# Kernel tuning notes

Measured on AMD Instinct MI355X. Metric: run time of the kernel, lower is better.

## Reference

```python
import math
import jax, jax.numpy as jnp
from jax import lax

D_MODEL = 1024
BATCH = 8
SEQ = 2048
DEPTH = 4

N_META = 16
N_MIXERS = 2
N_FOX = (DEPTH + 1) // 2
N_RWKV = DEPTH // 2
D_INNER = D_MODEL
FOX_HEAD_DIM = 64
FOX_HEADS = D_INNER // FOX_HEAD_DIM
Q_BLOCK = 128
FOX_IN = 4 * D_INNER + FOX_HEADS
RWKV_HEAD = 64
RWKV_HEADS = D_INNER // RWKV_HEAD
LORA_W = 64
LORA_A = 64
RWKV_IN = 4 * D_INNER + LORA_W + LORA_A
NORM_EPS = 1e-6
GN_EPS = 64e-5
DECAY_SCALE = math.exp(-0.5)


def _rmsnorm(x, g):
    xf = x.astype(jnp.float32)
    y = xf * lax.rsqrt(jnp.mean(xf * xf, axis=-1, keepdims=True) + NORM_EPS)
    return (y * g.astype(jnp.float32)).astype(x.dtype)


def _heads(t, n_heads, head_dim):
    B, L, _ = t.shape
    return t.reshape(B, L, n_heads, head_dim).transpose(0, 2, 1, 3)


def _fox_mixer(u, w_in, b_f, w_out):
    B, L, _ = u.shape
    p = u @ w_in
    q, k, v, gate, f_logit = jnp.split(p, [D_INNER, 2 * D_INNER, 3 * D_INNER, 4 * D_INNER], axis=-1)
    q = _heads(q, FOX_HEADS, FOX_HEAD_DIM) * (FOX_HEAD_DIM ** -0.5)
    k = _heads(k, FOX_HEADS, FOX_HEAD_DIM)
    v = _heads(v, FOX_HEADS, FOX_HEAD_DIM)
    log_f = jax.nn.log_sigmoid((f_logit + b_f).astype(jnp.float32))
    cum = jnp.cumsum(log_f, axis=1).transpose(0, 2, 1)
    outs = []
    for start in range(0, L, Q_BLOCK):
        stop = min(start + Q_BLOCK, L)
        logits = jnp.einsum('bhqd,bhkd->bhqk', q[:, :, start:stop], k[:, :, :stop]).astype(jnp.float32)
        logits = logits + cum[:, :, start:stop, None] - cum[:, :, None, :stop]
        causal = jnp.arange(stop)[None, :] <= jnp.arange(start, stop)[:, None]
        logits = jnp.where(causal, logits, -jnp.inf)
        prob = jax.nn.softmax(logits, axis=-1).astype(v.dtype)
        outs.append(jnp.einsum('bhqk,bhkd->bhqd', prob, v[:, :, :stop]))
    o = jnp.concatenate(outs, axis=2).transpose(0, 2, 1, 3).reshape(B, L, D_INNER)
    return (o * jax.nn.silu(gate)) @ w_out


def _wkv7_scan(r, decay, k, v, a_vec, b_vec):
    B, L, H, N = r.shape

    def step(S, inp):
        r_t, w_t, k_t, v_t, a_t, b_t = inp
        sa = jnp.einsum('bhvk,bhk->bhv', S, a_t)
        S = S * w_t[:, :, None, :] + sa[..., None] * b_t[:, :, None, :] + v_t[..., None] * k_t[:, :, None, :]
        return S, jnp.einsum('bhvk,bhk->bhv', S, r_t)

    seq = tuple(jnp.moveaxis(t, 1, 0) for t in (r, decay, k, v, a_vec, b_vec))
    S0 = jnp.zeros((B, H, N, N), jnp.float32)
    _, y = lax.scan(step, S0, seq)
    return jnp.moveaxis(y, 0, 1)


def _rwkv7_mixer(u, w_in, mu, w0, w_up, a0, a_up, k_k, k_a, r_k, ln_w, ln_b, w_out):
    B, L, _ = u.shape
    f32 = jnp.float32
    p = u @ w_in
    p_prev = jnp.pad(p, ((0, 0), (1, 0), (0, 0)))[:, :L]
    p = p + (p_prev - p) * mu
    r, k, v, gate, wd, ad = jnp.split(
        p, [D_INNER, 2 * D_INNER, 3 * D_INNER, 4 * D_INNER, 4 * D_INNER + LORA_W], axis=-1)
    w_log = (w0 + jnp.tanh(wd) @ w_up).astype(f32)
    decay = jnp.exp(-DECAY_SCALE * jax.nn.sigmoid(w_log))
    a = jax.nn.sigmoid((a0 + ad @ a_up).astype(f32))
    r = r.astype(f32)
    k = k.astype(f32)
    v = v.astype(f32)
    hs = lambda t: t.reshape(B, L, RWKV_HEADS, RWKV_HEAD)
    kk = hs(k * k_k.astype(f32))
    kk = kk / jnp.maximum(jnp.linalg.norm(kk, axis=-1, keepdims=True), 1e-12)
    k = k * (1.0 + (a - 1.0) * k_a.astype(f32))
    r_h, k_h, v_h = hs(r), hs(k), hs(v)
    y = _wkv7_scan(r_h, hs(decay), k_h, v_h, -kk, kk * hs(a))
    mean = jnp.mean(y, axis=-1, keepdims=True)
    var = jnp.mean(jnp.square(y - mean), axis=-1, keepdims=True)
    y = (y - mean) * lax.rsqrt(var + GN_EPS)
    y = y * ln_w.astype(f32).reshape(RWKV_HEADS, RWKV_HEAD) + ln_b.astype(f32).reshape(RWKV_HEADS, RWKV_HEAD)
    bonus = jnp.sum(r_h * k_h * r_k.astype(f32), axis=-1, keepdims=True) * v_h
    y = (y + bonus).reshape(B, L, D_INNER).astype(u.dtype)
    return (y * jax.nn.silu(gate)) @ w_out


def setup_inputs(seed: int = 0) -> dict:
    key = jax.random.key(seed)
    ks = jax.random.split(key, 20)
    f32 = jnp.float32
    D = D_MODEL
    nrm = lambda kk, shape, s: jax.random.normal(kk, shape, f32) * s
    return {
        'x': nrm(ks[0], (BATCH, SEQ, D), 1.0),
        'meta_tokens': nrm(ks[1], (N_META, D), 1.0),
        'norm_pre': 1.0 + nrm(ks[2], (DEPTH, D), 0.02),
        'norm_post': 1.0 + nrm(ks[3], (DEPTH, D), 0.02),
        'fox_w_in': nrm(ks[4], (N_FOX, D, FOX_IN), D ** -0.5),
        'fox_b_f': jax.random.uniform(ks[5], (N_FOX, FOX_HEADS), f32, 1.0, 5.0),
        'fox_w_out': nrm(ks[6], (N_FOX, D_INNER, D), D_INNER ** -0.5),
        'rwkv_w_in': nrm(ks[7], (N_RWKV, D, RWKV_IN), D ** -0.5),
        'rwkv_mu': jax.random.uniform(ks[8], (N_RWKV, RWKV_IN), f32, 0.0, 1.0),
        'rwkv_w0': -0.5 + nrm(ks[9], (N_RWKV, D_INNER), 0.5),
        'rwkv_w_up': nrm(ks[10], (N_RWKV, LORA_W, D_INNER), 0.5 * LORA_W ** -0.5),
        'rwkv_a0': nrm(ks[11], (N_RWKV, D_INNER), 0.1),
        'rwkv_a_up': nrm(ks[12], (N_RWKV, LORA_A, D_INNER), 0.5 * LORA_A ** -0.5),
        'rwkv_k_k': 0.85 + nrm(ks[13], (N_RWKV, D_INNER), 0.05),
        'rwkv_k_a': 1.0 + nrm(ks[14], (N_RWKV, D_INNER), 0.05),
        'rwkv_r_k': nrm(ks[15], (N_RWKV, RWKV_HEADS, RWKV_HEAD), 0.1),
        'rwkv_ln_w': 1.0 + nrm(ks[16], (N_RWKV, D_INNER), 0.02),
        'rwkv_ln_b': nrm(ks[17], (N_RWKV, D_INNER), 0.02),
        'rwkv_w_out': nrm(ks[18], (N_RWKV, D_INNER, D), D_INNER ** -0.5),
    }


def reference(x, meta_tokens, norm_pre, norm_post, fox_w_in, fox_b_f, fox_w_out,
              rwkv_w_in, rwkv_mu, rwkv_w0, rwkv_w_up, rwkv_a0, rwkv_a_up, rwkv_k_k,
              rwkv_k_a, rwkv_r_k, rwkv_ln_w, rwkv_ln_b, rwkv_w_out):
    B = x.shape[0]
    meta = jnp.broadcast_to(meta_tokens[None].astype(x.dtype), (B, N_META, D_MODEL))
    h = jnp.concatenate([meta, x], axis=1)
    for i in range(DEPTH):
        j = i // N_MIXERS
        u = _rmsnorm(h, norm_pre[i])
        if i % N_MIXERS == 0:
            m = _fox_mixer(u, fox_w_in[j], fox_b_f[j], fox_w_out[j])
        else:
            m = _rwkv7_mixer(u, rwkv_w_in[j], rwkv_mu[j], rwkv_w0[j], rwkv_w_up[j], rwkv_a0[j],
                             rwkv_a_up[j], rwkv_k_k[j], rwkv_k_a[j], rwkv_r_k[j], rwkv_ln_w[j],
                             rwkv_ln_b[j], rwkv_w_out[j])
        h = h + _rmsnorm(m, norm_post[i])
    return h[:, N_META:]
```

## Files before the change

kernel.hip:

```cpp
#include <hip/hip_runtime.h>
#include <hip/hip_cooperative_groups.h>
#include <cstdio>
#include <cstdint>
namespace cg = cooperative_groups;
__device__ __forceinline__ int opaque_tid() { int t = threadIdx.x; asm volatile("" : "+v"(t)); return t; }
__device__ __forceinline__ int opaque_bid() { int t = blockIdx.x; asm volatile("" : "+s"(t)); return t; }
__device__ __forceinline__ int opaque_grid() { int t = gridDim.x; asm volatile("" : "+s"(t)); return t; }
namespace pg8 {
#define PG8_LAS __attribute__((address_space(3)))
typedef unsigned short bf16_t;
typedef short bf16x8 __attribute__((ext_vector_type(8)));
typedef float f32x4 __attribute__((ext_vector_type(4)));
typedef unsigned u32x4 __attribute__((ext_vector_type(4)));
constexpr int BM = 256, BK = 64, HALF = 128, HTB = HALF * BK * 2  , STAGE_BYTES = 8 * HTB, NXCD = 8, WGM = 8;

__host__ __device__ __forceinline__ int lds_byte(int r, int c) { const int st = (r >> 4) * 2 + (c >> 5), rr = r & 15, cc = c & 31, ob = rr * 64 + cc * 2; return st * 1024 + (ob ^ (((ob >> 9) & 1) << 5)); }
__host__ __device__ __forceinline__ void stage_rc(int b, int& R, int& C) { const int st = b / 1024, sb = b % 1024, swz = sb ^ (((sb >> 9) & 1) << 5); R = (st >> 1) * 16 + swz / 64; C = (st & 1) * 32 + (swz % 64) / 2; }
__host__ __device__ __forceinline__ int perm32(int rho) { const int n = rho >> 4, i = rho & 15; return 8 * (i >> 2) + 4 * n + (i & 3); }

struct Unit { int pm, pn; };
struct Gemm { const bf16_t* A; const bf16_t* Bt; int M, N, K; };

struct StaticOrder {
    int nM, nN, nwg, G, c;
// ... 311 lines not shown
                for (int hd = 0; hd < 16; ++hd) { float s = 0.f;
#pragma unroll
                    for (int j = 0; j < 4; ++j) { const f32x4 w = *((const LAS f32x4*)(WfT + hd * 1024) + lane + 64 * j); s += (v[j][0] * w[0] + v[j][1] * w[1]) + (v[j][2] * w[2] + v[j][3] * w[3]); }
                    s = wave_sum(s); if (lane == hd) mine = s; }
                if (lane < 16) { const float xx = mine + bfv; const float lf = fminf(xx, 0.f) - log1pf(__expf(-fabsf(xx))); CUM[(size_t)m * 16 + lane] = lf * LOG2E; }
            }
        }
    }
}

__device__ __forceinline__ void phase_cumsum(const Params& p, LAS unsigned char* lds) {
    const int tid = opaque_tid(); LAS float* s = (LAS float*)lds;
    float* CUM = (float*)(p.ws + WS_CUM);
    for (int j = BID; j < 128; j += GRD) {
        const int b = j >> 4, hd = j & 15; float* base = CUM + (size_t)b * LP * 16 + hd;
        float v[5]; float tot = 0.f;
#pragma unroll
        for (int e = 0; e < 5; ++e) { const int t = tid * 5 + e; v[e] = (t < LP) ? base[(size_t)t * 16] : 0.f; tot += v[e]; }
        s[tid] = tot; __syncthreads();
        for (int off = 1; off < 512; off <<= 1) { const float a = (tid >= off) ? s[tid - off] : 0.f; __syncthreads(); s[tid] += a; __syncthreads(); }
        float run = s[tid] - tot;
#pragma unroll
        for (int e = 0; e < 5; ++e) { const int t = tid * 5 + e; run += v[e]; if (t < LP) base[(size_t)t * 16] = run; }
        __syncthreads();
    }
}

__device__ __forceinline__ void phase_attn(const Params& p, LAS unsigned char* lds) {
    const int tid = opaque_tid(), lane = tid & 63, wid = __builtin_amdgcn_readfirstlane(tid >> 6), r32 = lane & 31, hi = lane >> 5;
    LAS bf16_t* Ks = (LAS bf16_t*)lds;
    LAS bf16_t* Vt = Ks + 2 * 64 * 72;
    LAS float* cks = (LAS float*)(lds + 2 * 2 * 64 * 72 * 2);
    const bf16_t* P = (const bf16_t*)(p.ws + WS_C);
    const float* CUM = (const float*)(p.ws + WS_CUM);
    bf16_t* OG = (bf16_t*)(p.ws + WS_B);
    const int kr = tid >> 3, kc = tid & 7;
    for (int u = BID; u < 1152; u += GRD) {
        const int qb = 8 - u / 128, bh = u % 128, b = bh >> 4, h = bh & 15;
        const int q0 = qb * 256;
        int NT = (q0 + 256) / 64; if (NT > LP / 64) NT = LP / 64;
        const int qw0 = q0 + 32 * wid;
        const bool active = qw0 < LP;
        const int jmax = (qw0 + 31) >> 6;
        const size_t rowb = (size_t)b * LP;
        bf16x8 qr[4];
#pragma unroll
        for (int d0 = 0; d0 < 4; ++d0) qr[d0] = active ? *(const bf16x8*)(P + (rowb + qw0 + r32) * 4096 + h * 64 + d0 * 16 + hi * 8) : (bf16x8){0, 0, 0, 0, 0, 0, 0, 0};
        const bf16_t* kg = P + (rowb + kr) * 4096 + 1024 + h * 64 + kc * 8;
        const bf16_t* vg = kg + 1024;
        const float* cgp = CUM + (rowb + (tid & 63)) * 16 + h;
        u32x4 kreg = *(const u32x4*)kg, vreg = *(const u32x4*)vg; float creg = (tid < 64) ? cgp[0] : 0.f;
#define STORE_TILE(buf) do { *(LAS u32x4*)(Ks + (buf) * 4608 + kr * 72 + kc * 8) = kreg; \
        LAS bf16_t* vt_ = Vt + (buf) * 4608 + (kc * 8) * 72 + kr; \
        vt_[0 * 72] = (bf16_t)(vreg.x & 0xffffu); vt_[1 * 72] = (bf16_t)(vreg.x >> 16); vt_[2 * 72] = (bf16_t)(vreg.y & 0xffffu); vt_[3 * 72] = (bf16_t)(vreg.y >> 16); \
        vt_[4 * 72] = (bf16_t)(vreg.z & 0xffffu); vt_[5 * 72] = (bf16_t)(vreg.z >> 16); vt_[6 * 72] = (bf16_t)(vreg.w & 0xffffu); vt_[7 * 72] = (bf16_t)(vreg.w >> 16); \
        if (tid < 64) cks[(buf) * 64 + tid] = creg; } while (0)
        STORE_TILE(0);
        __syncthreads();
        float m_run = -INFINITY, l_run = 0.f;
        f32x16 o0, o1;
#pragma unroll
        for (int r = 0; r < 16; ++r) { o0[r] = 0.f; o1[r] = 0.f; }
        for (int j = 0; j < NT; ++j) {
            const int buf = j & 1;
            if (j + 1 < NT) { kreg = *(const u32x4*)(kg + (size_t)(j + 1) * 64 * 4096); vreg = *(const u32x4*)(vg + (size_t)(j + 1) * 64 * 4096); if (tid < 64) creg = cgp[(size_t)(j + 1) * 64 * 16]; }
            if (active && j <= jmax) {
                const LAS bf16_t* Kb = Ks + buf * 4608; const LAS bf16_t* Vb = Vt + buf * 4608; const LAS float* cb = cks + buf * 64;
                f32x16 p0, p1;
#pragma unroll
                for (int i = 0; i < 4; ++i) { const f32x4 c0 = *(const LAS f32x4*)(cb + 8 * i + 4 * hi), c1 = *(const LAS f32x4*)(cb + 32 + 8 * i + 4 * hi);
#pragma unroll
                    for (int e = 0; e < 4; ++e) { p0[4 * i + e] = -c0[e]; p1[4 * i + e] = -c1[e]; } }
#pragma unroll
                for (int d0 = 0; d0 < 4; ++d0) {
                    const bf16x8 a0 = *(const LAS bf16x8*)(Kb + r32 * 72 + d0 * 16 + hi * 8), a1 = *(const LAS bf16x8*)(Kb + (32 + r32) * 72 + d0 * 16 + hi * 8);
                    p0 = __builtin_amdgcn_mfma_f32_32x32x16_bf16(a0, qr[d0], p0, 0, 0, 0); p1 = __builtin_amdgcn_mfma_f32_32x32x16_bf16(a1, qr[d0], p1, 0, 0, 0);
                }
                if (64 * j + 63 > qw0) {
                    const int qpos = qw0 + r32;
#pragma unroll
                    for (int r = 0; r < 16; ++r) { const int kv = 64 * j + (r & 3) + 8 * (r >> 2) + 4 * hi; if (kv > qpos) p0[r] = -INFINITY; if (kv + 32 > qpos) p1[r] = -INFINITY; }
                }
                float mx = fmaxf(p0[0], p1[0]);
#pragma unroll
                for (int r = 1; r < 16; ++r) mx = fmaxf(mx, fmaxf(p0[r], p1[r]));
                mx = fmaxf(mx, __shfl_xor(mx, 32));
                const float m_new = fmaxf(m_run, mx);
                const float alpha = __builtin_amdgcn_exp2f(m_run - m_new);
                m_run = m_new;
                float sum = 0.f;
#pragma unroll
                for (int r = 0; r < 16; ++r) { p0[r] = __builtin_amdgcn_exp2f(p0[r] - m_new); p1[r] = __builtin_amdgcn_exp2f(p1[r] - m_new); sum += p0[r] + p1[r]; }
                l_run = l_run * alpha + sum;
#pragma unroll
                for (int r = 0; r < 16; ++r) { o0[r] *= alpha; o1[r] *= alpha; }
#pragma unroll
                for (int c = 0; c < 4; ++c) {
                    u32x4 pw;
                    if (c < 2) { pw.x = pk2(p0[8 * c + 0], p0[8 * c + 1]); pw.y = pk2(p0[8 * c + 2], p0[8 * c + 3]); pw.z = pk2(p0[8 * c + 4], p0[8 * c + 5]); pw.w = pk2(p0[8 * c + 6], p0[8 * c + 7]); }
                    else { const int c2 = c - 2; pw.x = pk2(p1[8 * c2 + 0], p1[8 * c2 + 1]); pw.y = pk2(p1[8 * c2 + 2], p1[8 * c2 + 3]); pw.z = pk2(p1[8 * c2 + 4], p1[8 * c2 + 5]); pw.w = pk2(p1[8 * c2 + 6], p1[8 * c2 + 7]); }
                    const bf16x8 pf = __builtin_bit_cast(bf16x8, pw);
                    {   const s16x4 lo = *(const LAS s16x4*)(Vb + r32 * 72 + 16 * c + 4 * hi), h4 = *(const LAS s16x4*)(Vb + r32 * 72 + 16 * c + 4 * hi + 8);
                        const bf16x8 vf = (bf16x8){lo[0], lo[1], lo[2], lo[3], h4[0], h4[1], h4[2], h4[3]};
                        o0 = __builtin_amdgcn_mfma_f32_32x32x16_bf16(vf, pf, o0, 0, 0, 0); }
                    {   const s16x4 lo = *(const LAS s16x4*)(Vb + (32 + r32) * 72 + 16 * c + 4 * hi), h4 = *(const LAS s16x4*)(Vb + (32 + r32) * 72 + 16 * c + 4 * hi + 8);
                        const bf16x8 vf = (bf16x8){lo[0], lo[1], lo[2], lo[3], h4[0], h4[1], h4[2], h4[3]};
                        o1 = __builtin_amdgcn_mfma_f32_32x32x16_bf16(vf, pf, o1, 0, 0, 0); }
                }
            }
            if (j + 1 < NT) STORE_TILE(buf ^ 1);
            __syncthreads();
        }
#undef STORE_TILE
        if (active) {
            const float l = l_run + __shfl_xor(l_run, 32); const float inv = 1.f / l;
            const size_t row = rowb + qw0 + r32;
#pragma unroll
            for (int dh = 0; dh < 2; ++dh)
#pragma unroll
                for (int i = 0; i < 4; ++i) {
                    const int dcol = h * 64 + 32 * dh + 8 * i + 4 * hi;
                    const u32x2 gw_ = *(const u32x2*)(P + row * 4096 + 3072 + dcol);
                    const float g0 = bflo(gw_.x), g1 = bfhi(gw_.x), g2 = bflo(gw_.y), g3 = bfhi(gw_.y);
                    const float a0 = (dh ? o1[4 * i + 0] : o0[4 * i + 0]) * inv, a1 = (dh ? o1[4 * i + 1] : o0[4 * i + 1]) * inv, a2 = (dh ? o1[4 * i + 2] : o0[4 * i + 2]) * inv, a3 = (dh ? o1[4 * i + 3] : o0[4 * i + 3]) * inv;
                    u32x2 w; w.x = pk2(a0 * g0 * sigmoidf_(g0), a1 * g1 * sigmoidf_(g1)); w.y = pk2(a2 * g2 * sigmoidf_(g2), a3 * g3 * sigmoidf_(g3));
                    *(u32x2*)(OG + row * 1024 + dcol) = w;
                }
        }
    }
}

__device__ __forceinline__ void phase_lora(const Params& p, LAS unsigned char* lds, int jr) {
    const int tid = opaque_tid();
    LAS float* tw = (LAS float*)lds;
    LAS float* ad = tw + 1024;
    const bf16_t* PL = (const bf16_t*)(p.ws + WS_PL);
    bf16_t* LD = (bf16_t*)(p.ws + WS_LD); bf16_t* AA = (bf16_t*)(p.ws + WS_AA);
    const float* mu = p.rwkv_mu + (size_t)jr * RWKV_IN + 4096;
    const float* w_up = p.rwkv_w_up + (size_t)jr * 64 * 1024; const float* a_up = p.rwkv_a_up + (size_t)jr * 64 * 1024;
    const int c0 = tid, c1 = tid + 512;
    const float w00 = p.rwkv_w0[jr * 1024 + c0], w01 = p.rwkv_w0[jr * 1024 + c1], a00 = p.rwkv_a0[jr * 1024 + c0], a01 = p.rwkv_a0[jr * 1024 + c1];
    const int st = tid >> 5, scq = tid & 31;
    const f32x4 mu4 = *(const f32x4*)(mu + 4 * scq);
    for (int tile = BID; tile < MROWS / 16; tile += GRD) {
        const int m0 = tile * 16;
        {   const int row = m0 + st, tpos = row % LP;
            const u32x2 cw = *(const u32x2*)(PL + (size_t)row * 256 + 4 * scq);
            u32x2 pw = (u32x2){0u, 0u}; if (tpos > 0) pw = *(const u32x2*)(PL + (size_t)(row - 1) * 256 + 4 * scq);
            float cv[4] = {bflo(cw.x), bfhi(cw.x), bflo(cw.y), bfhi(cw.y)}, pv[4] = {bflo(pw.x), bfhi(pw.x), bflo(pw.y), bfhi(pw.y)};
#pragma unroll
            for (int e = 0; e < 4; ++e) { const int c = 4 * scq + e; const float val = cv[e] + (pv[e] - cv[e]) * mu4[e];
                if (c < 64) tw[c * 16 + st] = tanhf(val); else ad[(c - 64) * 16 + st] = val; }
        }
        __syncthreads();
        float wa0[16], wa1[16], aa0[16], aa1[16];
#pragma unroll
        for (int t = 0; t < 16; ++t) { wa0[t] = 0.f; wa1[t] = 0.f; aa0[t] = 0.f; aa1[t] = 0.f; }
#pragma unroll 2
        for (int j = 0; j < 64; ++j) {
            const float wu0 = w_up[j * 1024 + c0], wu1 = w_up[j * 1024 + c1], au0 = a_up[j * 1024 + c0], au1 = a_up[j * 1024 + c1];
#pragma unroll
            for (int q = 0; q < 4; ++q) { const f32x4 t4 = *(const LAS f32x4*)(tw + j * 16 + 4 * q), a4 = *(const LAS f32x4*)(ad + j * 16 + 4 * q);
#pragma unroll
                for (int e = 0; e < 4; ++e) { wa0[4 * q + e] += t4[e] * wu0; wa1[4 * q + e] += t4[e] * wu1; aa0[4 * q + e] += a4[e] * au0; aa1[4 * q + e] += a4[e] * au1; } }
        }
#pragma unroll
        for (int t = 0; t < 16; ++t) { const size_t row = (size_t)(m0 + t);
            LD[row * 1024 + c0] = (bf16_t)(pk2(-DECAY_SCALE * LOG2E * sigmoidf_(w00 + wa0[t]), 0.f) & 0xffffu);
            LD[row * 1024 + c1] = (bf16_t)(pk2(-DECAY_SCALE * LOG2E * sigmoidf_(w01 + wa1[t]), 0.f) & 0xffffu);
            AA[row * 1024 + c0] = (bf16_t)(pk2(sigmoidf_(a00 + aa0[t]), 0.f) & 0xffffu);
            AA[row * 1024 + c1] = (bf16_t)(pk2(sigmoidf_(a01 + aa1[t]), 0.f) & 0xffffu); }
        __syncthreads();
    }
}

__device__ __forceinline__ void phase_scan(const Params& p, LAS unsigned char* lds, int jr) {
    const int tid = opaque_tid(), lane = tid & 63, wid = __builtin_amdgcn_readfirstlane(tid >> 6);
    LAS float* vec = (LAS float*)lds;
    LAS float* ypart = vec + 2 * 6144;
    const bf16_t* P = (const bf16_t*)(p.ws + WS_C);
    const bf16_t* LD = (const bf16_t*)(p.ws + WS_LD); const bf16_t* AA = (const bf16_t*)(p.ws + WS_AA);
    bf16_t* Y = (bf16_t*)(p.ws + WS_B);
    constexpr int NCH = 130;
    const int ht = tid & 255, ds = ht >> 4, kq = lane & 15, rl = lane >> 4;
    for (int u = BID; u < 256; u += GRD) {
        const int bh = u >> 1, half = u & 1, b = bh >> 4, h = bh & 15;
        const int kcol = h * 64 + 4 * kq;
        const float* mu = p.rwkv_mu + (size_t)jr * RWKV_IN;
        f32x4 mur, muk, muv, kk4, ka4;
        u32x2 rw, kw, vw, rp, kp_, vp, lw, aw;
        if (wid >= 4) { mur = *(const f32x4*)(mu + kcol); muk = *(const f32x4*)(mu + 1024 + kcol); muv = *(const f32x4*)(mu + 2048 + kcol);
            kk4 = *(const f32x4*)(p.rwkv_k_k + jr * 1024 + kcol); ka4 = *(const f32x4*)(p.rwkv_k_a + jr * 1024 + kcol); }
#define SC_LOADRAW(ch) do { const int t_ = (ch) * 16 + ds; const size_t row_ = (size_t)b * LP + t_; const bf16_t* pr_ = P + row_ * 4096 + kcol; \
        rw = *(const u32x2*)pr_; kw = *(const u32x2*)(pr_ + 1024); vw = *(const u32x2*)(pr_ + 2048); \
        rp = (u32x2){0u, 0u}; kp_ = rp; vp = rp; \
        if (t_ > 0) { rp = *(const u32x2*)(pr_ - 4096); kp_ = *(const u32x2*)(pr_ - 4096 + 1024); vp = *(const u32x2*)(pr_ - 4096 + 2048); } \
        lw = *(const u32x2*)(LD + row_ * 1024 + kcol); aw = *(const u32x2*)(AA + row_ * 1024 + kcol); } while (0)
#define SC_DERIVE(buf) do { \
        const f32x4 rc = {bflo(rw.x), bfhi(rw.x), bflo(rw.y), bfhi(rw.y)}, kc_ = {bflo(kw.x), bfhi(kw.x), bflo(kw.y), bfhi(kw.y)}, vc = {bflo(vw.x), bfhi(vw.x), bflo(vw.y), bfhi(vw.y)}; \
        const f32x4 rpv = {bflo(rp.x), bfhi(rp.x), bflo(rp.y), bfhi(rp.y)}, kpv = {bflo(kp_.x), bfhi(kp_.x), bflo(kp_.y), bfhi(kp_.y)}, vpv = {bflo(vp.x), bfhi(vp.x), bflo(vp.y), bfhi(vp.y)}; \
        const f32x4 ldv = {bflo(lw.x), bfhi(lw.x), bflo(lw.y), bfhi(lw.y)}, av = {bflo(aw.x), bfhi(aw.x), bflo(aw.y), bfhi(aw.y)}; \
        const f32x4 rlp = rc + (rpv - rc) * mur, klp = kc_ + (kpv - kc_) * muk, vlp = vc + (vpv - vc) * muv; \
        const f32x4 kkv = klp * kk4; \
        float ss = (kkv[0] * kkv[0] + kkv[1] * kkv[1]) + (kkv[2] * kkv[2] + kkv[3] * kkv[3]); \
        ss = red16(ss); \
        const float inv = 1.f / fmaxf(sqrtf(ss), 1e-12f); \
        const f32x4 kkn = kkv * inv; \
        const f32x4 kpr = klp * (1.f + (av - 1.f) * ka4); \
        f32x4 wv; wv[0] = __builtin_amdgcn_exp2f(ldv[0]); wv[1] = __builtin_amdgcn_exp2f(ldv[1]); wv[2] = __builtin_amdgcn_exp2f(ldv[2]); wv[3] = __builtin_amdgcn_exp2f(ldv[3]); \
        LAS float* vs = vec + (buf) * 6144 + ds * 384 + 4 * kq; \
        *(LAS f32x4*)(vs) = wv; *(LAS f32x4*)(vs + 64) = -kkn; *(LAS f32x4*)(vs + 128) = kkn * av; *(LAS f32x4*)(vs + 192) = kpr; *(LAS f32x4*)(vs + 256) = rlp; *(LAS f32x4*)(vs + 320) = vlp; } while (0)
#define SC_YREDUCE(chunk, buf) do { \
        _Pragma("unroll") for (int j_ = 0; j_ < 8; ++j_) { const int idx_ = ht + 256 * j_; \
            const f32x4 x_ = *(const LAS f32x4*)(ypart + (buf) * 8192 + idx_ * 4); \
            float pa_ = x_[0] + x_[2], pb_ = x_[1] + x_[3]; \
            pa_ += dppf<0xB1>(pa_); pb_ += dppf<0xB1>(pb_); pa_ += dppf<0x4E>(pa_); pb_ += dppf<0x4E>(pb_); pa_ += dppf<0x141>(pa_); pb_ += dppf<0x141>(pb_); \
            if ((ht & 7) == 0) { const int g_ = idx_ >> 3, s_ = g_ >> 4, cw_ = (g_ >> 2) & 3, rl_ = g_ & 3; \
                *(unsigned*)(Y + ((size_t)b * LP + (chunk) * 16 + s_) * 1024 + h * 64 + 32 * half + 8 * cw_ + 2 * rl_) = pk2(pa_, pb_); } } } while (0)
        if (wid >= 4) { SC_LOADRAW(0); SC_DERIVE(0); SC_LOADRAW(1); }
        __syncthreads();
        f32x4 SA = {0.f, 0.f, 0.f, 0.f}, SB = {0.f, 0.f, 0.f, 0.f};
        if (wid < 4) __builtin_amdgcn_s_setprio(2);
        for (int ch = 0; ch < NCH; ++ch) {
            const int buf = ch & 1;
            if (wid < 4) {
                const LAS float* vb = vec + buf * 6144 + 4 * kq;
                const LAS float* vvp = vec + buf * 6144 + 320 + 32 * half + 8 * wid + 2 * rl;
                LAS float* yp = ypart + buf * 8192 + (wid * 64 + lane) * 2;
                f32x4 w4 = *(const LAS f32x4*)(vb), a4 = *(const LAS f32x4*)(vb + 64), b4 = *(const LAS f32x4*)(vb + 128), k4 = *(const LAS f32x4*)(vb + 192), r4 = *(const LAS f32x4*)(vb + 256);
                f32x2 vv = *(const LAS f32x2*)(vvp);
#pragma unroll
                for (int s = 0; s < 16; ++s) {
                    f32x4 nw = w4, na = a4, nb = b4, nk = k4, nr = r4; f32x2 nv = vv;
                    if (s < 15) { nw = *(const LAS f32x4*)(vb + (s + 1) * 384); na = *(const LAS f32x4*)(vb + (s + 1) * 384 + 64); nb = *(const LAS f32x4*)(vb + (s + 1) * 384 + 128);
                        nk = *(const LAS f32x4*)(vb + (s + 1) * 384 + 192); nr = *(const LAS f32x4*)(vb + (s + 1) * 384 + 256); nv = *(const LAS f32x2*)(vvp + (s + 1) * 384); }
                    float saA = __builtin_fmaf(SA[3], a4[3], __builtin_fmaf(SA[2], a4[2], __builtin_fmaf(SA[1], a4[1], SA[0] * a4[0])));
                    float saB = __builtin_fmaf(SB[3], a4[3], __builtin_fmaf(SB[2], a4[2], __builtin_fmaf(SB[1], a4[1], SB[0] * a4[0])));
                    saA += dppf<0xB1>(saA); saB += dppf<0xB1>(saB); saA += dppf<0x4E>(saA); saB += dppf<0x4E>(saB);
                    saA += dppf<0x141>(saA); saB += dppf<0x141>(saB); saA += dppf<0x140>(saA); saB += dppf<0x140>(saB);
                    SA = SA * w4 + vv[0] * k4 + saA * b4; SB = SB * w4 + vv[1] * k4 + saB * b4;
                    const float yA = __builtin_fmaf(SA[3], r4[3], __builtin_fmaf(SA[2], r4[2], __builtin_fmaf(SA[1], r4[1], SA[0] * r4[0])));
                    const float yB = __builtin_fmaf(SB[3], r4[3], __builtin_fmaf(SB[2], r4[2], __builtin_fmaf(SB[1], r4[1], SB[0] * r4[0])));
                    *(LAS f32x2*)(yp + s * 512) = (f32x2){yA, yB};
                    w4 = nw; a4 = na; b4 = nb; k4 = nk; r4 = nr; vv = nv;
                }
            } else {
                if (ch + 1 < NCH) SC_DERIVE(buf ^ 1);
                if (ch + 2 < NCH) SC_LOADRAW(ch + 2);
                if (ch > 0) SC_YREDUCE(ch - 1, buf ^ 1);
            }
            __syncthreads();
        }
        if (wid < 4) __builtin_amdgcn_s_setprio(0);
        else SC_YREDUCE(NCH - 1, (NCH - 1) & 1);
        __syncthreads();
#undef SC_LOADRAW
#undef SC_DERIVE
#undef SC_YREDUCE
    }
}

__device__ __forceinline__ void phase_r4(const Params& p, int jr) {
    const int tid = opaque_tid(), lane = tid & 63, wave = __builtin_amdgcn_readfirstlane(tid >> 6);
    const int gw = BID * 8 + wave, NGW = GRD * 8;
    const bf16_t* P = (const bf16_t*)(p.ws + WS_C); const bf16_t* AA = (const bf16_t*)(p.ws + WS_AA); const bf16_t* Y = (const bf16_t*)(p.ws + WS_B);
    bf16_t* YG = (bf16_t*)(p.ws + WS_LD);
    const float* mu = p.rwkv_mu + (size_t)jr * RWKV_IN;
    for (int it = gw; it < 2048; it += NGW) {
        const int tile = it >> 2, q = it & 3, c = 256 * q + 4 * lane;
        const f32x4 mur = *(const f32x4*)(mu + c), muk = *(const f32x4*)(mu + 1024 + c), muv = *(const f32x4*)(mu + 2048 + c), mug = *(const f32x4*)(mu + 3072 + c);
        const f32x4 ka4 = *(const f32x4*)(p.rwkv_k_a + jr * 1024 + c), rk4 = *(const f32x4*)(p.rwkv_r_k + jr * 1024 + c);
        const f32x4 lnw = *(const f32x4*)(p.rwkv_ln_w + jr * 1024 + c), lnb = *(const f32x4*)(p.rwkv_ln_b + jr * 1024 + c);
        const int m0 = tile * 33;
        f32x4 rp = {0.f, 0.f, 0.f, 0.f}, kp = rp, vp = rp, gp = rp;
        if (m0 % LP != 0) { const bf16_t* pr = P + (size_t)(m0 - 1) * 4096 + c;
            const u32x2 a = *(const u32x2*)pr, b2 = *(const u32x2*)(pr + 1024), c2 = *(const u32x2*)(pr + 2048), d2 = *(const u32x2*)(pr + 3072);
            rp = (f32x4){bflo(a.x), bfhi(a.x), bflo(a.y), bfhi(a.y)}; kp = (f32x4){bflo(b2.x), bfhi(b2.x), bflo(b2.y), bfhi(b2.y)};
            vp = (f32x4){bflo(c2.x), bfhi(c2.x), bflo(c2.y), bfhi(c2.y)}; gp = (f32x4){bflo(d2.x), bfhi(d2.x), bflo(d2.y), bfhi(d2.y)}; }
#pragma unroll 3
        for (int i = 0; i < 33; ++i) {
            const size_t row = (size_t)(m0 + i);
            const bf16_t* pr = P + row * 4096 + c;
            const u32x2 a = *(const u32x2*)pr, b2 = *(const u32x2*)(pr + 1024), c2 = *(const u32x2*)(pr + 2048), d2 = *(const u32x2*)(pr + 3072);
            const u32x2 aw = *(const u32x2*)(AA + row * 1024 + c), yw = *(const u32x2*)(Y + row * 1024 + c);
            const f32x4 rc = {bflo(a.x), bfhi(a.x), bflo(a.y), bfhi(a.y)}, kc = {bflo(b2.x), bfhi(b2.x), bflo(b2.y), bfhi(b2.y)};
            const f32x4 vc = {bflo(c2.x), bfhi(c2.x), bflo(c2.y), bfhi(c2.y)}, gc = {bflo(d2.x), bfhi(d2.x), bflo(d2.y), bfhi(d2.y)};
            const f32x4 av = {bflo(aw.x), bfhi(aw.x), bflo(aw.y), bfhi(aw.y)}, yv = {bflo(yw.x), bfhi(yw.x), bflo(yw.y), bfhi(yw.y)};
            const f32x4 rl = rc + (rp - rc) * mur, kl = kc + (kp - kc) * muk, vl = vc + (vp - vc) * muv, gl = gc + (gp - gc) * mug;
            rp = rc; kp = kc; vp = vc; gp = gc;
            const f32x4 kpr = kl * (1.f + (av - 1.f) * ka4);
            const f32x4 bt = rl * kpr * rk4;
            const float bonus = red16((bt[0] + bt[1]) + (bt[2] + bt[3]));
            const float mean = red16((yv[0] + yv[1]) + (yv[2] + yv[3])) * (1.f / 64.f);
            const f32x4 d = yv - mean;
            const float var = red16((d[0] * d[0] + d[1] * d[1]) + (d[2] * d[2] + d[3] * d[3])) * (1.f / 64.f);
            const float rstd = 1.0f / sqrtf(var + GN_EPS);
            const f32x4 o = (d * rstd * lnw + lnb) + bonus * vl;
            u32x2 w; w.x = pk2(o[0] * gl[0] * sigmoidf_(gl[0]), o[1] * gl[1] * sigmoidf_(gl[1])); w.y = pk2(o[2] * gl[2] * sigmoidf_(gl[2]), o[3] * gl[3] * sigmoidf_(gl[3]));
            *(u32x2*)(YG + row * 1024 + c) = w;
        }
    }
}

__global__ void __launch_bounds__(512, 2) fwd_megakernel(Params p) {
    extern __shared__ __attribute__((aligned(16))) unsigned char lds_raw[];
    LAS unsigned char* lds = (LAS unsigned char*)lds_raw;
    cg::grid_group grid = cg::this_grid();
    bf16_t* U = (bf16_t*)(p.ws + WS_B); bf16_t* WIN = (bf16_t*)(p.ws + WS_WIN); bf16_t* WOUT = (bf16_t*)(p.ws + WS_WOUT);
    bf16_t* P = (bf16_t*)(p.ws + WS_C); bf16_t* PL = (bf16_t*)(p.ws + WS_PL); float* MB = (float*)(p.ws + WS_C);
    phase_e<0>(p, lds, 0, -1);
    grid.sync();
#pragma unroll 1
    for (int layer = 0; layer < 4; ++layer) {
        const int jr = layer >> 1; const bool rw = (layer & 1) != 0;
        if (!rw) phase_cumsum(p, lds);
        {   pg8::Gemm g{U, WIN, MROWS, rw ? 4352 : 4096, 1024}; pg8::StaticOrder S; S.init(MROWS, rw ? 4352 : 4096, (int)GRD, (int)BID);
            pg8::EpiP E{P, PL, rw ? 1.f : 0.125f * LOG2E, rw ? 0 : 1024};
            pg8::gemm_phase<pg8::EpiP, pg8::StaticOrder, true, true>(lds, g, S, E); }
        grid.sync();
        if (!rw) { phase_attn(p, lds); grid.sync(); }
        else { phase_lora(p, lds, jr); grid.sync(); phase_scan(p, lds, jr); grid.sync(); phase_r4(p, jr); grid.sync(); }
        {   pg8::Gemm g{rw ? (const bf16_t*)(p.ws + WS_LD) : (const bf16_t*)(p.ws + WS_B), WOUT, MROWS, 1024, 1024}; pg8::StaticOrder S; S.init(MROWS, 1024, (int)GRD, (int)BID);
            pg8::EpiF32 E{MB, 1024};
            pg8::gemm_phase<pg8::EpiF32, pg8::StaticOrder, true, true>(lds, g, S, E); }
        grid.sync();
        phase_e<1>(p, lds, layer < 3 ? layer + 1 : -1, layer);
        if (layer < 3) grid.sync();
    }
}

extern "C" void kernel_launch(void* const* d_in, const int* in_sizes, int n_in, void* d_out, int out_size, void* d_ws, size_t ws_size, hipStream_t stream) {
    static int grid_blocks = 0;
    if (grid_blocks == 0) {
        if (n_in != 19 || ws_size < WS_END) { fprintf(stderr, "kernel_launch: unexpected inputs (n_in %d, ws %zu)\n", n_in, ws_size); grid_blocks = -1; return; }
        int dev = 0, cus = 0, per_cu = 0;
        hipGetDevice(&dev); hipDeviceGetAttribute(&cus, hipDeviceAttributeMultiprocessorCount, dev);
        if (hipFuncSetAttribute((const void*)fwd_megakernel, hipFuncAttributeMaxDynamicSharedMemorySize, LDS_BYTES) != hipSuccess) { fprintf(stderr, "kernel_launch: hipFuncSetAttribute failed\n"); grid_blocks = -1; return; }
        if (hipOccupancyMaxActiveBlocksPerMultiprocessor(&per_cu, (const void*)fwd_megakernel, 512, LDS_BYTES) != hipSuccess || per_cu < 1) { fprintf(stderr, "kernel_launch: occupancy query failed (%d)\n", per_cu); (void)hipGetLastError(); grid_blocks = -1; return; }
        grid_blocks = cus * (per_cu > 1 ? 1 : per_cu);
    }
    if (grid_blocks < 0) return;
    Params p{};
    const float** f = (const float**)&p;
    for (int i = 0; i < 19; ++i) f[i] = (const float*)d_in[i];
    p.out = (float*)d_out; p.ws = (unsigned char*)d_ws;
    void* args[] = {&p};
    hipError_t e = hipLaunchCooperativeKernel((const void*)fwd_megakernel, dim3(grid_blocks), dim3(512), args, LDS_BYTES, stream);
    if (e != hipSuccess) fprintf(stderr, "cooperative launch failed: %s (grid %d)\n", hipGetErrorString(e), grid_blocks);
}
```

Measured before the change: 3.021 ms.

## Replace cooperative grid.sync with hierarchical per-XCD atomic barrier

Swaps the cooperative-groups grid barriers inside the layer loop for a custom two-level barrier. Blocks first arrive on a per-XCD counter, then one leader per XCD arrives on a top-level counter, so cross-die atomic traffic is meant to shrink. Each launch adds a memset of the barrier area in the workspace, and the barrier relies on spin-waits with a timeout. It also assumes the barrier region at ws+16KB does not overlap other workspace data.

```diff
diff --git a/kernel.hip b/kernel.hip
--- a/kernel.hip
+++ b/kernel.hip
@@ -637,12 +637,84 @@
     }
 }
 
+#define XB_TMO      128
+#define XB_XCNT(j)  (256  + 64 * (j))
+#define XB_XSUB(j)  (1280 + 64 * (j))
+#define XB_XGEN(j)  (2304 + 64 * (j))
+#define XB_TOP      3328
+#define XB_TOPGEN   3392
+#define XCD_BAR_WORDS 3456
+#define XB_SPIN_CAP (1u << 18)
+
+__device__ __forceinline__ unsigned xb_ld(unsigned* p)              { return __hip_atomic_load(p, __ATOMIC_RELAXED, __HIP_MEMORY_SCOPE_AGENT); }
+__device__ __forceinline__ unsigned xb_add(unsigned* p, unsigned v) { return __hip_atomic_fetch_add(p, v, __ATOMIC_RELAXED, __HIP_MEMORY_SCOPE_AGENT); }
+__device__ __forceinline__ unsigned xb_xcc_id() { return (unsigned)__builtin_amdgcn_s_getreg((3 << 11) | 20) & 0xFu; }
+#define XB_SPIN(cond, bar) do { unsigned _sp = 0; while (cond) { __builtin_amdgcn_s_sleep(1); \
+    if ((++_sp & 255u) == 0u) { if (xb_ld(&(bar)[XB_TMO])) break; if (_sp > XB_SPIN_CAP) { atomicAdd(&(bar)[XB_TMO], 1u); break; } } } } while (0)
+
+struct XcdBarrier {
+    unsigned* bar; unsigned x;
+    volatile LAS unsigned* st;
+};
+
+__device__ __forceinline__ XcdBarrier xcd_barrier_post(unsigned* bar, volatile LAS unsigned* st) {
+    XcdBarrier b; b.bar = bar; b.x = xb_xcc_id(); b.st = st;
+    if (threadIdx.x == 0) (void)xb_add(&bar[XB_XCNT(b.x)], 1u);
+    return b;
+}
+__device__ __forceinline__ void xcd_barrier_complete(unsigned* bar, unsigned x, unsigned& nloc, unsigned& nx) {
+    const unsigned G = gridDim.x * gridDim.y * gridDim.z;
+    unsigned sum, cnt, mine, sp = 0u;
+    for (;;) {
+        sum = 0u; cnt = 0u; mine = 0u;
+#pragma unroll
+        for (unsigned j = 0; j < 16; ++j) { const unsigned c = xb_ld(&bar[XB_XCNT(j)]); sum += c; cnt += (c > 0u) ? 1u : 0u; mine = (j == x) ? c : mine; }
+        if (sum == G) break;
+        __builtin_amdgcn_s_sleep(1);
+        if ((++sp & 255u) == 0u) { if (xb_ld(&bar[XB_TMO])) break; if (sp > XB_SPIN_CAP) { atomicAdd(&bar[XB_TMO], 1u); break; } }
+    }
+    nloc = mine > 0u ? mine : 1u; nx = cnt > 0u ? cnt : 1u;
+}
+
+__device__ __forceinline__ void xcd_barrier(const XcdBarrier& b) {
+    asm volatile("s_waitcnt vmcnt(0)" ::: "memory");
+    __syncthreads();
+    if (threadIdx.x == 0) {
+        unsigned* bar = b.bar;
+        __builtin_amdgcn_s_waitcnt(0);
+        unsigned nloc = b.st[0], nx = b.st[1];
+        if (nloc == 0u) { xcd_barrier_complete(bar, b.x, nloc, nx); b.st[0] = nloc; b.st[1] = nx; }
+        const unsigned old = xb_add(&bar[XB_XSUB(b.x)], 1u);
+        const unsigned gen = old / nloc;
+        if (old + 1u == (gen + 1u) * nloc) {
+            __builtin_amdgcn_fence(__ATOMIC_RELEASE, "agent");
+            asm volatile("s_waitcnt vmcnt(0)" ::: "memory");
+            const unsigned og = xb_add(&bar[XB_TOP], 1u);
+            const unsigned tg = og / nx;
+            if (og + 1u == (tg + 1u) * nx) xb_add(&bar[XB_TOPGEN], 1u);
+            else XB_SPIN(xb_ld(&bar[XB_TOPGEN]) == tg, bar);
+            __builtin_amdgcn_fence(__ATOMIC_ACQUIRE, "agent");
+            xb_add(&bar[XB_XGEN(b.x)], 1u);
+            asm volatile("s_waitcnt vmcnt(0)" ::: "memory");
+        } else {
+            XB_SPIN(xb_ld(&bar[XB_XGEN(b.x)]) == gen, bar);
+            __builtin_amdgcn_fence(__ATOMIC_ACQUIRE, "agent");
+            asm volatile("s_waitcnt vmcnt(0)" ::: "memory");
+        }
+    }
+    __syncthreads();
+}
+
 __global__ void __launch_bounds__(512, 2) fwd_megakernel(Params p) {
     extern __shared__ __attribute__((aligned(16))) unsigned char lds_raw[];
     LAS unsigned char* lds = (LAS unsigned char*)lds_raw;
     cg::grid_group grid = cg::this_grid();
     bf16_t* U = (bf16_t*)(p.ws + WS_B); bf16_t* WIN = (bf16_t*)(p.ws + WS_WIN); bf16_t* WOUT = (bf16_t*)(p.ws + WS_WOUT);
     bf16_t* P = (bf16_t*)(p.ws + WS_C); bf16_t* PL = (bf16_t*)(p.ws + WS_PL); float* MB = (float*)(p.ws + WS_C);
+    volatile LAS unsigned* st = (volatile LAS unsigned*)(lds + LDS_BYTES - 64);
+    if (threadIdx.x < 2) st[threadIdx.x] = 0u;
+    __syncthreads();
+    XcdBarrier bar = xcd_barrier_post((unsigned*)p.ws + 4096, st);
     phase_e<0>(p, lds, 0, -1);
     grid.sync();
 #pragma unroll 1
@@ -652,15 +724,15 @@
         {   pg8::Gemm g{U, WIN, MROWS, rw ? 4352 : 4096, 1024}; pg8::StaticOrder S; S.init(MROWS, rw ? 4352 : 4096, (int)GRD, (int)BID);
             pg8::EpiP E{P, PL, rw ? 1.f : 0.125f * LOG2E, rw ? 0 : 1024};
             pg8::gemm_phase<pg8::EpiP, pg8::StaticOrder, true, true>(lds, g, S, E); }
-        grid.sync();
-        if (!rw) { phase_attn(p, lds); grid.sync(); }
-        else { phase_lora(p, lds, jr); grid.sync(); phase_scan(p, lds, jr); grid.sync(); phase_r4(p, jr); grid.sync(); }
+        xcd_barrier(bar);
+        if (!rw) { phase_attn(p, lds); xcd_barrier(bar); }
+        else { phase_lora(p, lds, jr); xcd_barrier(bar); phase_scan(p, lds, jr); xcd_barrier(bar); phase_r4(p, jr); xcd_barrier(bar); }
         {   pg8::Gemm g{rw ? (const bf16_t*)(p.ws + WS_LD) : (const bf16_t*)(p.ws + WS_B), WOUT, MROWS, 1024, 1024}; pg8::StaticOrder S; S.init(MROWS, 1024, (int)GRD, (int)BID);
             pg8::EpiF32 E{MB, 1024};
             pg8::gemm_phase<pg8::EpiF32, pg8::StaticOrder, true, true>(lds, g, S, E); }
-        grid.sync();
+        xcd_barrier(bar);
         phase_e<1>(p, lds, layer < 3 ? layer + 1 : -1, layer);
-        if (layer < 3) grid.sync();
+        if (layer < 3) xcd_barrier(bar);
     }
 }
 
@@ -675,6 +747,7 @@
         grid_blocks = cus * (per_cu > 1 ? 1 : per_cu);
     }
     if (grid_blocks < 0) return;
+    if (hipMemsetAsync(d_ws, 0, 65536, stream) != hipSuccess) { fprintf(stderr, "kernel_launch: memset failed\n"); return; }
     Params p{};
     const float** f = (const float**)&p;
     for (int i = 0; i < 19; ++i) f[i] = (const float*)d_in[i];
```

Result: faster. 2.605 ms (-13.8%).
